# Performance work log

Hardware: AMD Instinct MI355X
Metric: run time of the kernel (lower is better)

The kernel has to match this reference:

```python
"""Two-layer hybrid streaming-encoder trunk with sandwich RMSNorm.

Layer 0 (even): one combined input projection feeds two parallel head groups:
  A) LFM2-style gated short convolution  y = B * conv3(C * h)  (1024 channels, 8 groups of 128)
  B) chunked attention over the own chunk + 8 previous chunks with a clipped
     relative-position bias per head (8 heads x 128)
  Outputs are concatenated and sent through one output projection.
Layer 1 (odd): one combined input projection feeds two parallel head groups:
  C) HGRN2 gated linear recurrence with state expansion and a per-layer lower
     bound on the forget gate (8 heads, expand 128, dv 128), chunkwise form
  D) GLA linear attention with a low-rank data-dependent decay
     (4 heads, dk 128, dv 256), chunkwise form
  Outputs are concatenated and sent through one output projection.
Every layer: h += RMSNorm_post(mixer(RMSNorm_pre(h))); h += RMSNorm_post(MLP(RMSNorm_pre(h)))
with a squared-ReLU MLP of hidden width 4*D_MODEL.

Input x: (BATCH, SEQ, D_MODEL) float32.  Output: (BATCH, SEQ, D_MODEL).
"""
import jax, jax.numpy as jnp
from jax import lax
import numpy as np

D_MODEL = 2048
BATCH = 4
SEQ = 4096
DEPTH = 2

CHUNK = 64
EPS = 1e-6
MIX_HALF = D_MODEL // 2

CONV_WIDTH = 3
CONV_DIM = MIX_HALF
ATT_HEADS = 8
ATT_HEAD_DIM = MIX_HALF // ATT_HEADS
ATT_PAST_CHUNKS = 8
ATT_BAND = (ATT_PAST_CHUNKS + 1) * CHUNK
REL_CLIP = 256
REL_TABLE = (CHUNK - 1) + REL_CLIP + 1

HGRN_HEADS = 8
HGRN_EXPAND = 128
HGRN_DK_TOTAL = HGRN_HEADS * HGRN_EXPAND
HGRN_DV_TOTAL = MIX_HALF
HGRN_DV = HGRN_DV_TOTAL // HGRN_HEADS
GLA_HEADS = 4
GLA_DV_TOTAL = MIX_HALF
GLA_DK_TOTAL = GLA_DV_TOTAL // 2
GLA_DK = GLA_DK_TOTAL // GLA_HEADS
GLA_DV = GLA_DV_TOTAL // GLA_HEADS
GLA_GATE_RANK = 16
GLA_GATE_NORMALIZER = 16.0

EVEN_SIZES = (CONV_DIM, CONV_DIM, CONV_DIM, MIX_HALF, MIX_HALF, MIX_HALF)
ODD_SIZES = (HGRN_DK_TOTAL, HGRN_DK_TOTAL, HGRN_DV_TOTAL, HGRN_DV_TOTAL,
             GLA_DK_TOTAL, GLA_DK_TOTAL, GLA_DV_TOTAL, GLA_DV_TOTAL, GLA_GATE_RANK)
EVEN_IN = 3 * CONV_DIM + 3 * MIX_HALF
ODD_IN = 2 * HGRN_DK_TOTAL + 2 * HGRN_DV_TOTAL + 2 * GLA_DK_TOTAL + 2 * GLA_DV_TOTAL + GLA_GATE_RANK
D_FF = 4 * D_MODEL
N_EVEN = (DEPTH + 1) // 2
N_ODD = DEPTH // 2


def rmsnorm(x, g):
    x32 = x.astype(jnp.float32)
    y = x32 * lax.rsqrt(jnp.mean(x32 * x32, axis=-1, keepdims=True) + EPS)
    return (y * g.astype(jnp.float32)).astype(x.dtype)


def split_cols(t, sizes):
    idx = [int(v) for v in np.cumsum(sizes)[:-1]]
    return jnp.split(t, idx, axis=-1)


def short_conv_mixer(b_gate, c_gate, h, conv_w):
    u = c_gate * h
    s = u.shape[1]
    up = jnp.pad(u, ((0, 0), (CONV_WIDTH - 1, 0), (0, 0)))
    y = conv_w[0] * up[:, 0:s]
    for j in range(1, CONV_WIDTH):
        y = y + conv_w[j] * up[:, j:j + s]
    return b_gate * y


def chunked_band_attention(q, k, v, rel_bias):
    b, s, h, dh = q.shape
    nc = s // CHUNK
    pad = ((0, 0), (ATT_PAST_CHUNKS * CHUNK, 0), (0, 0), (0, 0))
    kp = jnp.pad(k, pad).reshape(b, nc + ATT_PAST_CHUNKS, CHUNK, h, dh)
    vp = jnp.pad(v, pad).reshape(b, nc + ATT_PAST_CHUNKS, CHUNK, h, dh)
    k_band = jnp.concatenate([kp[:, j:j + nc] for j in range(ATT_PAST_CHUNKS + 1)], axis=2)
    v_band = jnp.concatenate([vp[:, j:j + nc] for j in range(ATT_PAST_CHUNKS + 1)], axis=2)
    qc = q.reshape(b, nc, CHUNK, h, dh)
    scores = jnp.einsum('bnqhd,bnkhd->bhnqk', qc, k_band).astype(jnp.float32) * (dh ** -0.5)
    qi = np.arange(CHUNK)[:, None]
    ki = np.arange(ATT_BAND)[None, :]
    rel = ATT_PAST_CHUNKS * CHUNK + qi - ki
    idx = np.clip(rel, -(CHUNK - 1), REL_CLIP) + (CHUNK - 1)
    bias = rel_bias[:, idx].astype(jnp.float32)
    valid = (np.arange(nc)[:, None] + ki // CHUNK) >= ATT_PAST_CHUNKS
    scores = scores + bias[None, :, None]
    scores = jnp.where(valid[None, None, :, None, :], scores, -1e30)
    p = jax.nn.softmax(scores, axis=-1).astype(v.dtype)
    o = jnp.einsum('bhnqk,bnkhd->bnqhd', p, v_band)
    return o.reshape(b, s, h * dh)


def chunk_gated_recurrence(q, k, v, log_a):
    out_dtype = v.dtype
    b, s, h, dk = q.shape
    dv = v.shape[-1]
    nc = s // CHUNK

    def to_chunks(t):
        return t.astype(jnp.float32).reshape(b, nc, CHUNK, h, t.shape[-1]).transpose(1, 0, 3, 2, 4)

    qc, kc, vc = to_chunks(q), to_chunks(k), to_chunks(v)
    bc = jnp.cumsum(to_chunks(log_a), axis=3)
    causal = np.tril(np.ones((CHUNK, CHUNK), dtype=bool))[:, :, None]

    def step(state, inp):
        q_, k_, v_, b_ = inp
        diff = b_[:, :, :, None, :] - b_[:, :, None, :, :]
        decay = jnp.exp(jnp.where(causal, diff, -jnp.inf))
        scores = jnp.einsum('bhtd,bhsd,bhtsd->bhts', q_, k_, decay)
        o = jnp.einsum('bhts,bhse->bhte', scores, v_) + jnp.einsum('bhtd,bhde->bhte', q_ * jnp.exp(b_), state)
        b_last = b_[:, :, -1:, :]
        state = jnp.exp(b_last[:, :, 0, :])[..., None] * state + jnp.einsum('bhsd,bhse->bhde', k_ * jnp.exp(b_last - b_), v_)
        return state, o

    s0 = jnp.zeros((b, h, dk, dv), jnp.float32)
    _, o = lax.scan(step, s0, (qc, kc, vc, bc))
    return o.transpose(1, 0, 3, 2, 4).reshape(b, s, h, dv).astype(out_dtype)


def hgrn2_mixer(q_raw, f_raw, i_raw, g_raw, lb, norm_g):
    b, s, _ = q_raw.shape
    q = jax.nn.silu(q_raw).reshape(b, s, HGRN_HEADS, HGRN_EXPAND)
    f = lb + (1.0 - lb) * jax.nn.sigmoid(f_raw.astype(jnp.float32))
    log_f = jnp.log(f).reshape(b, s, HGRN_HEADS, HGRN_EXPAND)
    k = (1.0 - f).reshape(b, s, HGRN_HEADS, HGRN_EXPAND)
    i = i_raw.reshape(b, s, HGRN_HEADS, HGRN_DV)
    o = chunk_gated_recurrence(q, k, i, log_f)
    o = rmsnorm(o, norm_g.reshape(HGRN_HEADS, HGRN_DV)).reshape(b, s, HGRN_DV_TOTAL)
    return o * jax.nn.silu(g_raw)


def gla_mixer(q_raw, k_raw, v_raw, r_raw, a_lr, wa2, ba, norm_g):
    b, s, _ = q_raw.shape
    q = q_raw.reshape(b, s, GLA_HEADS, GLA_DK) * (GLA_DK ** -0.5)
    k = k_raw.reshape(b, s, GLA_HEADS, GLA_DK)
    v = v_raw.reshape(b, s, GLA_HEADS, GLA_DV)
    log_a = jax.nn.log_sigmoid((a_lr @ wa2 + ba).astype(jnp.float32)) / GLA_GATE_NORMALIZER
    o = chunk_gated_recurrence(q, k, v, log_a.reshape(b, s, GLA_HEADS, GLA_DK))
    o = rmsnorm(o, norm_g.reshape(GLA_HEADS, GLA_DV)).reshape(b, s, GLA_DV_TOTAL)
    return o * jax.nn.silu(r_raw)


def setup_inputs(seed: int = 0) -> dict:
    key = jax.random.key(seed)
    ks = jax.random.split(key, 16)
    f32 = jnp.float32
    nrm = lambda k, shape, sc: jax.random.normal(k, shape, f32) * sc
    return {
        "x": nrm(ks[0], (BATCH, SEQ, D_MODEL), 1.0),
        "norm_g": 1.0 + nrm(ks[1], (DEPTH, 4, D_MODEL), 0.02),
        "even_w_in": nrm(ks[2], (N_EVEN, D_MODEL, EVEN_IN), D_MODEL ** -0.5),
        "even_conv_w": nrm(ks[3], (N_EVEN, CONV_WIDTH, CONV_DIM), CONV_WIDTH ** -0.5),
        "even_rel_bias": nrm(ks[4], (N_EVEN, ATT_HEADS, REL_TABLE), 0.1),
        "even_w_out": nrm(ks[5], (N_EVEN, D_MODEL, D_MODEL), D_MODEL ** -0.5),
        "odd_w_in": nrm(ks[6], (N_ODD, D_MODEL, ODD_IN), D_MODEL ** -0.5),
        "hgrn_lb": nrm(ks[7], (DEPTH, HGRN_DK_TOTAL), 0.5),
        "hgrn_norm_g": 1.0 + nrm(ks[8], (N_ODD, HGRN_DV_TOTAL), 0.02),
        "gla_wa2": nrm(ks[9], (N_ODD, GLA_GATE_RANK, GLA_DK_TOTAL), GLA_GATE_RANK ** -0.5),
        "gla_ba": nrm(ks[10], (N_ODD, GLA_DK_TOTAL), 0.01),
        "gla_norm_g": 1.0 + nrm(ks[11], (N_ODD, GLA_DV_TOTAL), 0.02),
        "odd_w_out": nrm(ks[12], (N_ODD, D_MODEL, D_MODEL), D_MODEL ** -0.5),
        "mlp_w1": nrm(ks[13], (DEPTH, D_MODEL, D_FF), D_MODEL ** -0.5),
        "mlp_w2": nrm(ks[14], (DEPTH, D_FF, D_MODEL), D_FF ** -0.5),
    }


def reference(x, norm_g, even_w_in, even_conv_w, even_rel_bias, even_w_out,
              odd_w_in, hgrn_lb, hgrn_norm_g, gla_wa2, gla_ba, gla_norm_g, odd_w_out,
              mlp_w1, mlp_w2):
    b, s, _ = x.shape
    lb_soft = jax.nn.softmax(hgrn_lb.astype(jnp.float32), axis=0)
    lb_all = jnp.cumsum(lb_soft, axis=0) - lb_soft[0]
    h = x
    for l in range(DEPTH):
        g = norm_g[l]
        u = rmsnorm(h, g[0])
        if l % 2 == 0:
            e = l // 2
            proj = u @ even_w_in[e]
            b_gate, c_gate, hc, q, k, v = split_cols(proj, EVEN_SIZES)
            ya = short_conv_mixer(b_gate, c_gate, hc, even_conv_w[e])
            shp = (b, s, ATT_HEADS, ATT_HEAD_DIM)
            yb = chunked_band_attention(q.reshape(shp), k.reshape(shp), v.reshape(shp), even_rel_bias[e])
            y = jnp.concatenate([ya, yb], axis=-1) @ even_w_out[e]
        else:
            o_i = l // 2
            proj = u @ odd_w_in[o_i]
            hq, hf, hi, hg, gq, gk, gv, gr, ga = split_cols(proj, ODD_SIZES)
            yc = hgrn2_mixer(hq, hf, hi, hg, lb_all[l], hgrn_norm_g[o_i])
            yd = gla_mixer(gq, gk, gv, gr, ga, gla_wa2[o_i], gla_ba[o_i], gla_norm_g[o_i])
            y = jnp.concatenate([yc, yd], axis=-1) @ odd_w_out[o_i]
        h = h + rmsnorm(y, g[1])
        u = rmsnorm(h, g[2])
        z = jnp.square(jax.nn.relu(u @ mlp_w1[l])) @ mlp_w2[l]
        h = h + rmsnorm(z, g[3])
    return h
```

## Files before the change

### kernel.hip

```cpp
#include <hip/hip_runtime.h>
#include <hip/hip_cooperative_groups.h>
#include <cstdio>
namespace cg = cooperative_groups;

#ifndef ONE_LAUNCH
#define ONE_LAUNCH 1
#endif

typedef unsigned short bf16_t;
typedef short bf16x8 __attribute__((ext_vector_type(8)));
typedef float f32x4 __attribute__((ext_vector_type(4)));
typedef unsigned u32x4 __attribute__((ext_vector_type(4)));
typedef unsigned u32x2 __attribute__((ext_vector_type(2)));
#define LAS __attribute__((address_space(3)))

constexpr int DM = 2048, NTOK = 16384, SEQ = 4096, DFF = 8192;
constexpr int LDE = 5120;
constexpr int LDO = 5376;
constexpr float EPS = 1e-6f;

constexpr size_t WS_WOUT = 0;
constexpr size_t WS_W1 = 8388608;
constexpr size_t WS_W2 = WS_W1 + 33554432;
constexpr size_t WS_U = WS_W2 + 33554432;
constexpr size_t WS_BIG = WS_U + 67108864;
constexpr size_t WS_WIN = WS_BIG + 268435456;
constexpr size_t WS_YZ = WS_WIN + 30408704;
constexpr size_t WS_VT_E = WS_BIG + (size_t)NTOK * LDE * 2;
constexpr size_t WS_VT_O = WS_BIG + (size_t)NTOK * LDO * 2;
constexpr size_t WS_ST = WS_VT_O + 67108864;
constexpr size_t WS_DEC = WS_ST + 134217728;
constexpr size_t WS_BAR = WS_DEC + 3072 * 128 * 4;
constexpr size_t WS_RS = WS_BAR + 16384;
constexpr size_t WS_END = WS_RS + 65536;

constexpr int LDS_BYTES = 131072 + 4096;

__device__ __forceinline__ float bf2f(bf16_t v) { return __uint_as_float(((unsigned)v) << 16); }
typedef float f32x2 __attribute__((ext_vector_type(2)));
typedef __bf16 bf16x2v __attribute__((ext_vector_type(2)));
__device__ __forceinline__ unsigned pk2(float lo, float hi) { f32x2 v = {lo, hi}; bf16x2v b = __builtin_convertvector(v, bf16x2v); return __builtin_bit_cast(unsigned, b); }
__device__ __forceinline__ bf16_t f2bf(float f) { return __builtin_bit_cast(bf16_t, (__bf16)f); }
__device__ __forceinline__ float wave_sum(float v) {
#pragma unroll
    for (int o = 1; o < 64; o <<= 1) v += __shfl_xor(v, o);
    return v;
}
__device__ __forceinline__ float frcp(float x) { return __builtin_amdgcn_rcpf(x); }
__device__ __forceinline__ float sigmoidf_(float x) { return frcp(1.f + __expf(-x)); }
#define LDS_WAIT() asm volatile("s_waitcnt lgkmcnt(0)" ::: "memory")
__device__ __forceinline__ float dpp_f(float v, int ctrl_sel) {
    const int x = __float_as_int(v); int y;
    if (ctrl_sel == 0) y = __builtin_amdgcn_update_dpp(x, x, 0xB1, 0xF, 0xF, false);
    else if (ctrl_sel == 1) y = __builtin_amdgcn_update_dpp(x, x, 0x4E, 0xF, 0xF, false);
    else if (ctrl_sel == 2) y = __builtin_amdgcn_update_dpp(x, x, 0x141, 0xF, 0xF, false);
    else y = __builtin_amdgcn_update_dpp(x, x, 0x140, 0xF, 0xF, false);
    return __int_as_float(y);
}
__device__ __forceinline__ float row16_max(float v) { v = fmaxf(v, dpp_f(v, 0)); v = fmaxf(v, dpp_f(v, 1)); v = fmaxf(v, dpp_f(v, 2)); v = fmaxf(v, dpp_f(v, 3)); return v; }
__device__ __forceinline__ float row16_sum(float v) { v += dpp_f(v, 0); v += dpp_f(v, 1); v += dpp_f(v, 2); v += dpp_f(v, 3); return v; }

namespace pg8 {
constexpr int BM = 256, BK = 64, HALF = 128, HTB = HALF * BK * 2, STAGE_BYTES = 8 * HTB, NXCD = 8, WGM = 8;
__host__ __device__ __forceinline__ int lds_byte(int r, int c) { const int st = (r >> 4) * 2 + (c >> 5), rr = r & 15, cc = c & 31, ob = rr * 64 + cc * 2; return st * 1024 + (ob ^ (((ob >> 9) & 1) << 5)); }
__host__ __device__ __forceinline__ void stage_rc(int b, int& R, int& C) { const int st = b / 1024, sb = b % 1024, swz = sb ^ (((sb >> 9) & 1) << 5); R = (st >> 1) * 16 + swz / 64; C = (st & 1) * 32 + (swz % 64) / 2; }
__host__ __device__ __forceinline__ int perm32(int rho) { const int n = rho >> 4, i = rho & 15; return 8 * (i >> 2) + 4 * n + (i & 3); }
struct Unit { int pm, pn; };
struct Gemm { const bf16_t* A; const bf16_t* Bt; int M, N, K; };
struct StaticOrder {
    int nM, nN, nwg, G, c;
    __device__ void init(int M, int N, int G_, int c_) { nM = M / BM; nN = N / BM; nwg = nM * nN; G = G_; c = c_; }
    __device__ bool next(int i, Unit& u) const {
        const long L = (long)i * G + c; if (L >= nwg) return false;
        int wgid = (int)L; { const int q = nwg / NXCD, r = nwg % NXCD, xcd = wgid % NXCD, off = wgid / NXCD; wgid = (xcd < r ? xcd * (q + 1) : r * (q + 1) + (xcd - r) * q) + off; }
        const int nig = WGM * nN, gid = wgid / nig, fm = gid * WGM, gsz = (nM - fm) < WGM ? (nM - fm) : WGM;
        u.pm = fm + ((wgid % nig) % gsz); u.pn = (wgid % nig) / gsz; return true;
    }
};
template <int ACT, int RS> struct EpiB {
    static constexpr bool PERM = true;
    bf16_t* O; int ldc; const float* rs;
    __device__ __forceinline__ void load_rs(const Unit& u, int wr, int fr, float (&rsv)[8]) const {
        if (RS == 1) {
#pragma unroll
            for (int q = 0; q < 8; ++q) rsv[q] = rs[u.pm * BM + wr * 64 + fr + (q >> 2) * HALF + (q & 3) * 16]; }
    }
    __device__ __forceinline__ void operator()(const f32x4 (&acc)[2][2][4][2], const Unit& u, int wr, int wc, int fr, int fq, const float (&rsv)[8]) const {
        const int row0 = u.pm * BM + wr * 64 + fr, col0 = u.pn * BM + wc * 32 + 8 * fq;
        f32x4 cs[2][2];
        if (RS == 2) {
#pragma unroll
            for (int bj = 0; bj < 2; ++bj) { cs[bj][0] = *(const f32x4*)(rs + col0 + bj * HALF); cs[bj][1] = *(const f32x4*)(rs + col0 + bj * HALF + 4); } }
#pragma unroll
        for (int ai = 0; ai < 2; ++ai)
#pragma unroll
            for (int m = 0; m < 4; ++m) { const int row = row0 + ai * HALF + m * 16; bf16_t* rowp = O + (size_t)row * ldc + col0;
                float rsc = 1.f; if (RS == 1) rsc = rsv[ai * 4 + m];
#pragma unroll
                for (int bj = 0; bj < 2; ++bj) { f32x4 v0 = acc[ai][bj][m][0], v1 = acc[ai][bj][m][1];
                    if (RS == 1) { v0 *= rsc; v1 *= rsc; }
                    if (RS == 2) { v0 *= cs[bj][0]; v1 *= cs[bj][1]; }
                    if (ACT == 1) {
#pragma unroll
                        for (int j = 0; j < 4; ++j) { float a = fmaxf(v0[j], 0.f), b = fmaxf(v1[j], 0.f); v0[j] = a * a; v1[j] = b * b; } }
                    u32x4 w; w.x = pk2(v0[0], v0[1]); w.y = pk2(v0[2], v0[3]); w.z = pk2(v1[0], v1[1]); w.w = pk2(v1[2], v1[3]);
                    *(u32x4*)(rowp + bj * HALF) = w; } }
    }
};

template <class Epi, class Sched>
__device__ __forceinline__ void gemm_phase(LAS unsigned char* lds, const Gemm g, const Sched& S, const Epi& E) {
    const int tid = threadIdx.x, wid = __builtin_amdgcn_readfirstlane(tid >> 6), lane = tid & 63, wr = wid >> 2, wc = wid & 3, fr = lane & 15, fq = lane >> 4;
    const int K = g.K, nt = K / BK;
    unsigned voffA[2], voffB[2];
#pragma unroll
    for (int i = 0; i < 2; ++i) { int R, C; stage_rc(tid * 16 + i * 8192, R, C); const int Rb = Epi::PERM ? ((R & ~31) + perm32(R & 31)) : R;
        voffA[i] = (unsigned)(R * K + C) * 2u; voffB[i] = (unsigned)(Rb * K + C) * 2u; }
    const size_t kstep = (size_t)(BK * 2);
    const size_t hstep = (size_t)HALF * K * 2;
    const size_t tstep = 2 * hstep;
    const unsigned ldsw = (unsigned)wid * 1024u;
    const int aoff = lds_byte(wr * 64 + fr, fq * 8), boff = lds_byte(wc * 32 + fr, fq * 8);
#define PG8_SA(b, h) (((b) * 2 + (h)) * HTB)
#define PG8_SB(b, h) ((4 + (b) * 2 + (h)) * HTB)
#define PG8_STAGE(bufoff, gbase, voff) do { _Pragma("unroll") for (int _i = 0; _i < 2; ++_i) \
        __builtin_amdgcn_global_load_lds((const unsigned*)((const char*)(gbase) + (voff)[_i]), (LAS unsigned*)(lds + (bufoff) + ldsw + _i * 8192), 16, 0, 0); } while (0)
#define PG8_LDA(dst, b, h) do { _Pragma("unroll") for (int m = 0; m < 4; ++m) _Pragma("unroll") for (int k = 0; k < 2; ++k) dst[m][k] = *(const LAS bf16x8*)(lds + PG8_SA(b, h) + aoff + m * 2048 + k * 1024); } while (0)
#define PG8_LDB(dst, b, h) do { _Pragma("unroll") for (int n = 0; n < 2; ++n) _Pragma("unroll") for (int k = 0; k < 2; ++k) dst[n][k] = *(const LAS bf16x8*)(lds + PG8_SB(b, h) + boff + n * 2048 + k * 1024); } while (0)
#define PG8_MMA(ai, bj, At, Bt) do { __builtin_amdgcn_s_setprio(1); _Pragma("unroll") for (int m = 0; m < 4; ++m) _Pragma("unroll") for (int n = 0; n < 2; ++n) _Pragma("unroll") for (int k = 0; k < 2; ++k) \
        acc[ai][bj][m][n] = __builtin_amdgcn_mfma_f32_16x16x32_bf16(Bt[n][k], At[m][k], acc[ai][bj][m][n], 0, 0, 0); __builtin_amdgcn_s_setprio(0); } while (0)
#define PG8_WAIT_V(n) asm volatile("s_waitcnt vmcnt(" #n ")" ::: "memory")
#define PG8_WAIT_L(n) asm volatile("s_waitcnt lgkmcnt(" #n ")" ::: "memory")
#define PG8_BAR __builtin_amdgcn_s_barrier()
#define PG8_SCHED __builtin_amdgcn_sched_barrier(0)
    Unit cur, nxt; int ui = 0;
    if (!S.next(0, cur)) return;
    f32x4 acc[2][2][4][2];
#pragma unroll
    for (int a = 0; a < 2; ++a)
// ... 96 lines not shown
    for (int row0 = gw; row0 < NTOK; row0 += 2 * NGW) {
        f32x4 h[2][4][2]; u32x4 yw[2][4], hw[2][4];
#pragma unroll
        for (int rr = 0; rr < 2; ++rr) { const size_t rb = (size_t)(row0 + rr * NGW) * DM;
#pragma unroll
            for (int j = 0; j < 4; ++j) { const int col = 512 * j + 8 * lane;
                if (MODE == 0) { h[rr][j][0] = *(const f32x4*)(xin + rb + col); h[rr][j][1] = *(const f32x4*)(xin + rb + col + 4); }
                else { hw[rr][j] = *(const u32x4*)(hb + rb + col); yw[rr][j] = *(const u32x4*)(ysrc + rb + col); } } }
#pragma unroll
        for (int rr = 0; rr < 2; ++rr) {
            const int row = row0 + rr * NGW; const size_t rb = (size_t)row * DM;
            if (MODE != 0) {
                float y[4][8]; float ss = 0.f;
#pragma unroll
                for (int j = 0; j < 4; ++j) {
#pragma unroll
                    for (int e = 0; e < 4; ++e) { y[j][2 * e] = __uint_as_float(yw[rr][j][e] << 16); y[j][2 * e + 1] = __uint_as_float(yw[rr][j][e] & 0xffff0000u);
                        h[rr][j][e >> 1][(2 * e) & 3] = __uint_as_float(hw[rr][j][e] << 16); h[rr][j][e >> 1][(2 * e + 1) & 3] = __uint_as_float(hw[rr][j][e] & 0xffff0000u); }
#pragma unroll
                    for (int e = 0; e < 8; ++e) ss += y[j][e] * y[j][e]; }
                const float rs = rsqrtf(wave_sum(ss) * (1.f / DM) + EPS);
#pragma unroll
                for (int j = 0; j < 4; ++j) { const int col = 512 * j + 8 * lane; const f32x4 ga = *(const f32x4*)(g1 + col), gb = *(const f32x4*)(g1 + col + 4);
#pragma unroll
                    for (int e = 0; e < 4; ++e) { h[rr][j][0][e] += y[j][e] * rs * ga[e]; h[rr][j][1][e] += y[j][4 + e] * rs * gb[e]; }
                    if (MODE == 2) { *(f32x4*)(out + rb + col) = h[rr][j][0]; *(f32x4*)(out + rb + col + 4) = h[rr][j][1]; } }
            }
            if (MODE != 2) {
                float ss = 0.f;
#pragma unroll
                for (int j = 0; j < 4; ++j)
#pragma unroll
                    for (int e = 0; e < 4; ++e) ss += h[rr][j][0][e] * h[rr][j][0][e] + h[rr][j][1][e] * h[rr][j][1][e];
                const float rs = rsqrtf(wave_sum(ss) * (1.f / DM) + EPS);
                if (lane == 0) rsout[row] = rs;
#pragma unroll
                for (int j = 0; j < 4; ++j) { const int col = 512 * j + 8 * lane;
                    u32x4 o; o.x = pk2(h[rr][j][0][0], h[rr][j][0][1]); o.y = pk2(h[rr][j][0][2], h[rr][j][0][3]);
                    o.z = pk2(h[rr][j][1][0], h[rr][j][1][1]); o.w = pk2(h[rr][j][1][2], h[rr][j][1][3]);
                    *(u32x4*)(hb + rb + col) = o; }
            }
        }
    }
}

__device__ __forceinline__ void conv_phase(const bf16_t* __restrict__ P, const float* __restrict__ cw, bf16_t* __restrict__ ycat) {
    const int nthr = gridDim.x * 512;
#pragma unroll 2
    for (int it = blockIdx.x * 512 + threadIdx.x; it < NTOK * 128; it += nthr) {
        const int t = it >> 7, c0 = (it & 127) * 8, tp = t & (SEQ - 1);
        const bf16_t* row = P + (size_t)t * LDE + c0;
        const u32x4 bg = *(const u32x4*)(row), c2 = *(const u32x4*)(row + 1024), h2 = *(const u32x4*)(row + 2048);
        u32x4 c1 = (u32x4){0, 0, 0, 0}, h1 = c1, cz = c1, hz = c1;
        if (tp >= 1) { c1 = *(const u32x4*)(row - LDE + 1024); h1 = *(const u32x4*)(row - LDE + 2048); }
        if (tp >= 2) { cz = *(const u32x4*)(row - 2 * LDE + 1024); hz = *(const u32x4*)(row - 2 * LDE + 2048); }
        float o[8];
#pragma unroll
        for (int e = 0; e < 8; ++e) {
            const int sh = (e & 1) ? 0 : 16; const int w = e >> 1;
            auto get = [&](const u32x4& v) { return __uint_as_float((v[w] << sh) & 0xffff0000u); };
            const float u2 = get(c2) * get(h2), u1 = get(c1) * get(h1), u0 = get(cz) * get(hz);
            const float y = cw[c0 + e] * u0 + cw[1024 + c0 + e] * u1 + cw[2048 + c0 + e] * u2;
            o[e] = get(bg) * y;
        }
        u32x4 w; w.x = pk2(o[0], o[1]); w.y = pk2(o[2], o[3]); w.z = pk2(o[4], o[5]); w.w = pk2(o[6], o[7]);
        *(u32x4*)(ycat + (size_t)t * DM + c0) = w;
    }
}
// ... 15 lines not shown
        { const bf16_t* qp = P + (size_t)(tok0 + 16 * w4 + r) * LDE + 3072 + head * 128 + 8 * q8;
#pragma unroll
          for (int kk = 0; kk < 4; ++kk) qf[kk] = *(const bf16x8*)(qp + 32 * kk); }
        float m[4], l[4]; f32x4 o[8];
#pragma unroll
        for (int j = 0; j < 4; ++j) { m[j] = -1e30f; l[j] = 0.f; }
#pragma unroll
        for (int i = 0; i < 8; ++i) o[i] = (f32x4){0.f, 0.f, 0.f, 0.f};
        const int js0 = (n < 8 ? 8 - n : 0);
        u32x4 kreg[4], vreg[4];
        { const int ktok0 = tok0 + (js0 - 8) * 64;
#pragma unroll
          for (int i = 0; i < 4; ++i) { const int ch = ltid + 256 * i;
              kreg[i] = *(const u32x4*)(P + (size_t)(ktok0 + (ch >> 4)) * LDE + 4096 + head * 128 + (ch & 15) * 8);
              vreg[i] = *(const u32x4*)(VT + (size_t)(head * 128 + (ch >> 3)) * NTOK + ktok0 + (ch & 7) * 8); } }
        for (int js = js0; js <= 8; ++js) {
            __syncthreads();
#pragma unroll
            for (int i = 0; i < 4; ++i) { const int ch = ltid + 256 * i;
                *(u32x4*)(kS + (ch >> 4) * 136 + (ch & 15) * 8) = kreg[i];
                *(u32x4*)(vS + (ch >> 3) * 72 + (ch & 7) * 8) = vreg[i]; }
            __syncthreads();
            if (js < 8) { const int ktok0 = tok0 + (js + 1 - 8) * 64;
#pragma unroll
                for (int i = 0; i < 4; ++i) { const int ch = ltid + 256 * i;
                    kreg[i] = *(const u32x4*)(P + (size_t)(ktok0 + (ch >> 4)) * LDE + 4096 + head * 128 + (ch & 15) * 8);
                    vreg[i] = *(const u32x4*)(VT + (size_t)(head * 128 + (ch >> 3)) * NTOK + ktok0 + (ch & 7) * 8); } }
            f32x4 s[4];
#pragma unroll
            for (int nt = 0; nt < 4; ++nt) { s[nt] = (f32x4){0.f, 0.f, 0.f, 0.f};
#pragma unroll
                for (int kk = 0; kk < 4; ++kk) { const bf16x8 kf = *(const bf16x8*)(kS + (16 * nt + r) * 136 + 32 * kk + 8 * q8);
                    s[nt] = __builtin_amdgcn_mfma_f32_16x16x32_bf16(qf[kk], kf, s[nt], 0, 0, 0); } }
            const float* bT = bS + (16 * w4 + 4 * q8 - r + 63 + (8 - js) * 64);
            float mx[4];
            if (js <= 3) {
                const float cb = bS[639];
#pragma unroll
                for (int j = 0; j < 4; ++j) { float t = -1e30f;
#pragma unroll
                    for (int nt = 0; nt < 4; ++nt) { const float v = s[nt][j] * scale + cb; s[nt][j] = v; t = fmaxf(t, v); }
                    mx[j] = row16_max(t); }
            } else {
#pragma unroll
                for (int j = 0; j < 4; ++j) { float t = -1e30f;
#pragma unroll
                    for (int nt = 0; nt < 4; ++nt) { const float v = s[nt][j] * scale + bT[j - 16 * nt]; s[nt][j] = v; t = fmaxf(t, v); }
                    mx[j] = row16_max(t); }
            }
            bool grow = false;
#pragma unroll
            for (int j = 0; j < 4; ++j) grow = grow || (mx[j] > m[j] + 8.f);
            if (__any(grow)) {
#pragma unroll
                for (int j = 0; j < 4; ++j) { const float mn = fmaxf(m[j], mx[j]); const float al = __builtin_amdgcn_exp2f(m[j] - mn); m[j] = mn; l[j] *= al;
#pragma unroll
                    for (int i = 0; i < 8; ++i) o[i][j] *= al; }
            }
#pragma unroll
            for (int j = 0; j < 4; ++j) { float ps = 0.f;
#pragma unroll
                for (int nt = 0; nt < 4; ++nt) { const float pp = __builtin_amdgcn_exp2f(s[nt][j] - m[j]); ps += pp; pS[(16 * w4 + 4 * q8 + j) * 72 + 16 * nt + r] = f2bf(pp); }
                l[j] += ps; }
            LDS_WAIT();
#pragma unroll
            for (int kk = 0; kk < 2; ++kk) { const bf16x8 pf = *(const bf16x8*)(pS + (16 * w4 + r) * 72 + 32 * kk + 8 * q8);
#pragma unroll
                for (int i = 0; i < 8; ++i) { const bf16x8 vf = *(const bf16x8*)(vS + (16 * i + r) * 72 + 32 * kk + 8 * q8);
                    o[i] = __builtin_amdgcn_mfma_f32_16x16x32_bf16(pf, vf, o[i], 0, 0, 0); } }
        }
#pragma unroll
        for (int j = 0; j < 4; ++j) { float lt = l[j];
#pragma unroll
            for (int ofs = 1; ofs < 16; ofs <<= 1) lt += __shfl_xor(lt, ofs);
            const float inv = frcp(lt);
            bf16_t* op = ycat + (size_t)(tok0 + 16 * w4 + 4 * q8 + j) * DM + 1024 + head * 128 + r;
#pragma unroll
            for (int i = 0; i < 8; ++i) op[16 * i] = f2bf(o[i][j] * inv); }
    }
}

template <int KIND, bool WANT_Q>
__device__ __forceinline__ void decay_qk(const Params& p, const bf16_t* __restrict__ P, int tok0, int hd, int d, int tq, float (&bl)[16], float (&kv)[16], float (&qv)[16]) {
    const int col = hd * 128 + d;
    const bf16_t* rp = P + (size_t)(tok0 + 16 * tq) * LDO;
    if (KIND == 0) {
        const float lb = frcp(1.f + __expf(p.hgrn_lb[col] - p.hgrn_lb[1024 + col]));
        float run = 0.f;
#pragma unroll
        for (int jj = 0; jj < 16; ++jj) {
            const float fr = bf2f(rp[(size_t)jj * LDO + 1024 + col]);
            const float f = lb + (1.f - lb) * sigmoidf_(fr);
            run += __logf(f); bl[jj] = run; kv[jj] = 1.f - f;
            if (WANT_Q) { const float qr = bf2f(rp[(size_t)jj * LDO + col]); qv[jj] = qr * sigmoidf_(qr); }
        }
    } else {
// ... 260 lines not shown
        __builtin_amdgcn_s_waitcnt(0);
        unsigned nloc = b.st[0], nx = b.st[1];
        if (nloc == 0u) { xcd_barrier_complete(bar, b.x, nloc, nx); b.st[0] = nloc; b.st[1] = nx; }
        const unsigned old = xb_add(&bar[XB_XSUB(b.x)], 1u);
        const unsigned gen = old / nloc;
        if (old + 1u == (gen + 1u) * nloc) {
            __builtin_amdgcn_fence(__ATOMIC_RELEASE, "agent");
            asm volatile("s_waitcnt vmcnt(0)" ::: "memory");
            const unsigned og = xb_add(&bar[XB_TOP], 1u);
            const unsigned tg = og / nx;
            if (og + 1u == (tg + 1u) * nx) xb_add(&bar[XB_TOPGEN], 1u);
            else XB_SPIN(xb_ld(&bar[XB_TOPGEN]) == tg, bar);
            __builtin_amdgcn_fence(__ATOMIC_ACQUIRE, "agent");
            xb_add(&bar[XB_XGEN(b.x)], 1u);
            asm volatile("s_waitcnt vmcnt(0)" ::: "memory");
        } else {
            XB_SPIN(xb_ld(&bar[XB_XGEN(b.x)]) == gen, bar);
            __builtin_amdgcn_fence(__ATOMIC_ACQUIRE, "agent");
            asm volatile("s_waitcnt vmcnt(0)" ::: "memory");
        }
    }
    __syncthreads();
}

__global__ void __launch_bounds__(512, 2) fwd_kernel(Params p) {
    extern __shared__ __attribute__((aligned(16))) unsigned char smem[];
    cg::grid_group grid = cg::this_grid();
    const int tid = threadIdx.x, lane = tid & 63, wave = tid >> 6;
    const int G = gridDim.x, gw = blockIdx.x * 8 + wave, NGW = G * 8;
    unsigned char* ws = p.ws;
    bf16_t* Wout = (bf16_t*)(ws + WS_WOUT); bf16_t* W1t = (bf16_t*)(ws + WS_W1); bf16_t* W2t = (bf16_t*)(ws + WS_W2); bf16_t* Win = (bf16_t*)(ws + WS_WIN);
    bf16_t* U = (bf16_t*)(ws + WS_U); bf16_t* BIG = (bf16_t*)(ws + WS_BIG); bf16_t* YZ = (bf16_t*)(ws + WS_YZ);
    bf16_t* VTE = (bf16_t*)(ws + WS_VT_E); bf16_t* VTO = (bf16_t*)(ws + WS_VT_O); bf16_t* ST = (bf16_t*)(ws + WS_ST); float* DEC = (float*)(ws + WS_DEC);
    float* RS = (float*)(ws + WS_RS); bf16_t* YC = (bf16_t*)p.out;
    float* scr = (float*)(smem + wave * 8448);
    LAS unsigned char* lds = (LAS unsigned char*)smem;
    const int lo = p.ph_lo, hi = p.ph_hi;
#define IN(k) (lo <= (k) && (k) < hi)
#define SEAM(k) do { if (IN(k) && IN((k) + 1)) xcd_barrier(xbar); } while (0)
    if (lo < 0) grid.sync();
    volatile LAS unsigned* xst = (volatile LAS unsigned*)(lds + 131072 + 1024);
    if (tid < 4) xst[tid] = 0u;
    __syncthreads();
    XcdBarrier xbar; xbar.bar = (unsigned*)(ws + WS_BAR); xbar.x = 0; xbar.st = xst;
    if (hi - lo > 1) xbar = xcd_barrier_post((unsigned*)(ws + WS_BAR), xst);

    if (IN(0)) {
        cvt_seg(p.even_w_in, DM, 6144, 0, 5120, Win, 0, p.norm_g, scr, gw, NGW, lane);
        cvt_seg(p.even_w_in, DM, 6144, 5120, 1024, Win, 5120, p.norm_g, scr, gw, NGW, lane);
        cvt_seg(p.even_w_out, DM, DM, 0, DM, Wout, 0, nullptr, scr, gw, NGW, lane);
        cvt_seg(p.w1, DM, DFF, 0, DFF, W1t, 0, p.norm_g + 2 * DM, scr, gw, NGW, lane);
        cvt_seg(p.w2, DFF, DM, 0, DM, W2t, 0, nullptr, scr, gw, NGW, lane);
        rowwise<0>(p.x, nullptr, nullptr, U, RS, nullptr, gw, NGW, lane);
    }
    SEAM(0);
    if (IN(1)) {
        { pg8::Gemm g{U, Win, NTOK, LDE, DM}; pg8::StaticOrder S; S.init(NTOK, LDE, G, blockIdx.x); pg8::EpiB<0, 1> E{BIG, LDE, RS}; pg8::gemm_phase(lds, g, S, E); }
        { pg8::Gemm g{Win + (size_t)5120 * DM, U, 1024, NTOK, DM}; pg8::StaticOrder S; S.init(1024, NTOK, G, blockIdx.x); pg8::EpiB<0, 2> E{VTE, NTOK, RS}; pg8::gemm_phase(lds, g, S, E); }
    }
    SEAM(1);
    if (IN(2)) { conv_phase(BIG, p.conv_w, YC); attn_phase(smem, BIG, VTE, p.rel_bias, YC); }
    SEAM(2);
    if (IN(3)) { pg8::Gemm g{YC, Wout, NTOK, DM, DM}; pg8::StaticOrder S; S.init(NTOK, DM, G, blockIdx.x); pg8::EpiB<0, 0> E{YZ, DM, nullptr}; pg8::gemm_phase(lds, g, S, E); }
    SEAM(3);
    if (IN(4)) rowwise<1>(nullptr, YZ, p.norm_g + 1 * DM, U, RS, nullptr, gw, NGW, lane);
    SEAM(4);
    if (IN(5)) { pg8::Gemm g{U, W1t, NTOK, DFF, DM}; pg8::StaticOrder S; S.init(NTOK, DFF, G, blockIdx.x); pg8::EpiB<1, 1> E{BIG, DFF, RS}; pg8::gemm_phase(lds, g, S, E); }
    SEAM(5);
    if (IN(6)) { pg8::Gemm g{BIG, W2t, NTOK, DM, DFF}; pg8::StaticOrder S; S.init(NTOK, DM, G, blockIdx.x); pg8::EpiB<0, 0> E{YZ, DM, nullptr}; pg8::gemm_phase(lds, g, S, E); }
    SEAM(6);
    if (IN(7)) {
        rowwise<1>(nullptr, YZ, p.norm_g + 3 * DM, U, RS, nullptr, gw, NGW, lane);
        const float* wi = p.odd_w_in;
        cvt_seg(wi, DM, 7184, 0, 2048, Win, 0, p.norm_g + 4 * DM, scr, gw, NGW, lane);
        cvt_seg(wi, DM, 7184, 3072, 2048, Win, 2048, p.norm_g + 4 * DM, scr, gw, NGW, lane);
        cvt_seg(wi, DM, 7184, 6144, 1040, Win, 4096, p.norm_g + 4 * DM, scr, gw, NGW, lane);
        cvt_seg(wi, DM, 7184, 2048, 1024, Win, 5376, p.norm_g + 4 * DM, scr, gw, NGW, lane);
        cvt_seg(wi, DM, 7184, 5120, 1024, Win, 6400, p.norm_g + 4 * DM, scr, gw, NGW, lane);
        cvt_seg(p.odd_w_out, DM, DM, 0, DM, Wout, 0, nullptr, scr, gw, NGW, lane);
        cvt_seg(p.w1 + (size_t)DM * DFF, DM, DFF, 0, DFF, W1t, 0, p.norm_g + 6 * DM, scr, gw, NGW, lane);
        cvt_seg(p.w2 + (size_t)DM * DFF, DFF, DM, 0, DM, W2t, 0, nullptr, scr, gw, NGW, lane);
    }
    SEAM(7);
    if (IN(8)) {
        { pg8::Gemm g{U, Win, NTOK, 5120, DM}; pg8::StaticOrder S; S.init(NTOK, 5120, G, blockIdx.x); pg8::EpiB<0, 1> E{BIG, LDO, RS}; pg8::gemm_phase(lds, g, S, E); }
        { pg8::Gemm g{Win + (size_t)5376 * DM, U, 2048, NTOK, DM}; pg8::StaticOrder S; S.init(2048, NTOK, G, blockIdx.x); pg8::EpiB<0, 2> E{VTO, NTOK, RS}; pg8::gemm_phase(lds, g, S, E); }
        if (wave < 4) {
            const int r = lane & 15, q8 = lane >> 4, t0 = (blockIdx.x * 4 + wave) * 16;
            if (t0 < NTOK) {
                const bf16_t* ap = U + (size_t)(t0 + r) * DM + 8 * q8;
                const bf16_t* bp = Win + (size_t)(5120 + r) * DM + 8 * q8;
                f32x4 acc = (f32x4){0.f, 0.f, 0.f, 0.f};
#pragma unroll 8
                for (int kk = 0; kk < DM / 32; ++kk) { const bf16x8 a = *(const bf16x8*)(ap + 32 * kk), b = *(const bf16x8*)(bp + 32 * kk);
                    acc = __builtin_amdgcn_mfma_f32_16x16x32_bf16(a, b, acc, 0, 0, 0); }
#pragma unroll
                for (int j = 0; j < 4; ++j) BIG[(size_t)(t0 + 4 * q8 + j) * LDO + 5120 + r] = f2bf(acc[j] * RS[t0 + 4 * q8 + j]);
            }
        }
    }
    SEAM(8);
    if (IN(9)) {
        int par = 0;
        for (int it = blockIdx.x; it < 2048; it += G) { passA_item<0>(p, smem, BIG, VTO, ST, DEC, it, par); par ^= 1; }
        for (int it = blockIdx.x; it < 1024; it += G) { passA_item<1>(p, smem, BIG, VTO, ST, DEC, it, par); par ^= 1; }
    }
    SEAM(9);
    if (IN(10)) scan_phase(ST, DEC);
    SEAM(10);
    if (IN(11)) {
        for (int it = blockIdx.x; it < 2048; it += G) passC_item<0>(p, smem, BIG, VTO, ST, YC, it);
        for (int it = blockIdx.x; it < 1024; it += G) passC_item<1>(p, smem, BIG, VTO, ST, YC, it);
    }
    SEAM(11);
    if (IN(12)) { pg8::Gemm g{YC, Wout, NTOK, DM, DM}; pg8::StaticOrder S; S.init(NTOK, DM, G, blockIdx.x); pg8::EpiB<0, 0> E{YZ, DM, nullptr}; pg8::gemm_phase(lds, g, S, E); }
    SEAM(12);
    if (IN(13)) rowwise<1>(nullptr, YZ, p.norm_g + 5 * DM, U, RS, nullptr, gw, NGW, lane);
    SEAM(13);
    if (IN(14)) { pg8::Gemm g{U, W1t, NTOK, DFF, DM}; pg8::StaticOrder S; S.init(NTOK, DFF, G, blockIdx.x); pg8::EpiB<1, 1> E{BIG, DFF, RS}; pg8::gemm_phase(lds, g, S, E); }
    SEAM(14);
    if (IN(15)) { pg8::Gemm g{BIG, W2t, NTOK, DM, DFF}; pg8::StaticOrder S; S.init(NTOK, DM, G, blockIdx.x); pg8::EpiB<0, 0> E{YZ, DM, nullptr}; pg8::gemm_phase(lds, g, S, E); }
    SEAM(15);
    if (IN(16)) rowwise<2>(nullptr, YZ, p.norm_g + 7 * DM, U, nullptr, p.out, gw, NGW, lane);
#undef IN
#undef SEAM
}

constexpr int NPHASE = 17;

extern "C" void kernel_launch(void* const* d_in, const int* in_sizes, int n_in, void* d_out, int out_size, void* d_ws, size_t ws_size, hipStream_t stream) {
    static int grid = 0;
    if (grid == 0) {
        if (ws_size < WS_END) fprintf(stderr, "kernel_launch: workspace too small: %zu < %zu\n", ws_size, (size_t)WS_END);
        int dev = 0, cus = 0, per_cu = 0;
        hipGetDevice(&dev);
        hipDeviceGetAttribute(&cus, hipDeviceAttributeMultiprocessorCount, dev);
        if (hipFuncSetAttribute((const void*)fwd_kernel, hipFuncAttributeMaxDynamicSharedMemorySize, LDS_BYTES) != hipSuccess) fprintf(stderr, "kernel_launch: hipFuncSetAttribute failed\n");
        if (hipOccupancyMaxActiveBlocksPerMultiprocessor(&per_cu, (const void*)fwd_kernel, 512, LDS_BYTES) != hipSuccess || per_cu < 1) { per_cu = 1; (void)hipGetLastError(); }
        grid = cus * (per_cu > 1 ? 1 : per_cu);
        if (grid <= 0) grid = 256;
    }
    Params p{};
    p.x = (const float*)d_in[0]; p.norm_g = (const float*)d_in[1]; p.even_w_in = (const float*)d_in[2]; p.conv_w = (const float*)d_in[3];
    p.rel_bias = (const float*)d_in[4]; p.even_w_out = (const float*)d_in[5]; p.odd_w_in = (const float*)d_in[6]; p.hgrn_lb = (const float*)d_in[7];
    p.hgrn_ng = (const float*)d_in[8]; p.wa2 = (const float*)d_in[9]; p.ba = (const float*)d_in[10]; p.gla_ng = (const float*)d_in[11];
    p.odd_w_out = (const float*)d_in[12]; p.w1 = (const float*)d_in[13]; p.w2 = (const float*)d_in[14];
    p.out = (float*)d_out; p.ws = (unsigned char*)d_ws;
#if ONE_LAUNCH
    (void)hipMemsetAsync((unsigned char*)d_ws + WS_BAR, 0, 16384, stream);
    p.ph_lo = 0; p.ph_hi = NPHASE;
    void* args[] = {&p};
    hipError_t e = hipLaunchCooperativeKernel((const void*)fwd_kernel, dim3(grid), dim3(512), args, LDS_BYTES, stream);
    if (e != hipSuccess) fprintf(stderr, "cooperative launch failed: %s (grid %d)\n", hipGetErrorString(e), grid);
#else
    for (int k = 0; k < NPHASE; ++k) {
        p.ph_lo = k; p.ph_hi = k + 1;
        hipLaunchKernelGGL(fwd_kernel, dim3(grid), dim3(512), LDS_BYTES, stream, p);
    }
#endif
}
```

Before: 3.539 ms.

## Fuse residual RMSNorm into output GEMM epilogues via per-row-panel counters

Replaces the separate rowwise residual-plus-RMSNorm passes after the mixer output and MLP down projections with a GEMM epilogue. Each tile atomically accumulates its row sums of squares, and the workgroups sharing a row panel spin on a counter until all eight column tiles are done. Each tile then applies the norm, updates the bf16 residual and accumulates sums of squares for the next pre-norm, which downstream GEMM epilogues turn into rsqrt. This removes two grid-wide barriers per layer and the YZ round trip through memory. In exchange it adds atomics and spin waits, assumes a fixed grid of 256 co-resident workgroups via the panel ordering, and makes the attention softmax always rescale instead of using the lazy threshold.

```diff
diff --git a/kernel.hip b/kernel.hip
--- a/kernel.hip
+++ b/kernel.hip
@@ -31,8 +31,10 @@
 constexpr size_t WS_ST = WS_VT_O + 67108864;
 constexpr size_t WS_DEC = WS_ST + 134217728;
 constexpr size_t WS_BAR = WS_DEC + 3072 * 128 * 4;
-constexpr size_t WS_RS = WS_BAR + 16384;
-constexpr size_t WS_END = WS_RS + 65536;
+constexpr size_t WS_SS = WS_BAR + 16384;
+constexpr size_t WS_PCNT = WS_SS + 8 * 65536;
+constexpr size_t WS_END = WS_PCNT + 4096;
+constexpr size_t WS_ZERO_BYTES = WS_END - WS_BAR;
 
 constexpr int LDS_BYTES = 131072 + 4096;
 
@@ -83,14 +85,16 @@
     __device__ __forceinline__ void load_rs(const Unit& u, int wr, int fr, float (&rsv)[8]) const {
         if (RS == 1) {
 #pragma unroll
-            for (int q = 0; q < 8; ++q) rsv[q] = rs[u.pm * BM + wr * 64 + fr + (q >> 2) * HALF + (q & 3) * 16]; }
+            for (int q = 0; q < 8; ++q) rsv[q] = __builtin_amdgcn_rsqf(rs[u.pm * BM + wr * 64 + fr + (q >> 2) * HALF + (q & 3) * 16] * (1.f / 2048.f) + 1e-6f); }
     }
     __device__ __forceinline__ void operator()(const f32x4 (&acc)[2][2][4][2], const Unit& u, int wr, int wc, int fr, int fq, const float (&rsv)[8]) const {
         const int row0 = u.pm * BM + wr * 64 + fr, col0 = u.pn * BM + wc * 32 + 8 * fq;
         f32x4 cs[2][2];
         if (RS == 2) {
 #pragma unroll
-            for (int bj = 0; bj < 2; ++bj) { cs[bj][0] = *(const f32x4*)(rs + col0 + bj * HALF); cs[bj][1] = *(const f32x4*)(rs + col0 + bj * HALF + 4); } }
+            for (int bj = 0; bj < 2; ++bj) { cs[bj][0] = *(const f32x4*)(rs + col0 + bj * HALF); cs[bj][1] = *(const f32x4*)(rs + col0 + bj * HALF + 4);
+#pragma unroll
+                for (int e = 0; e < 4; ++e) { cs[bj][0][e] = __builtin_amdgcn_rsqf(cs[bj][0][e] * (1.f / 2048.f) + 1e-6f); cs[bj][1][e] = __builtin_amdgcn_rsqf(cs[bj][1][e] * (1.f / 2048.f) + 1e-6f); } } }
 #pragma unroll
         for (int ai = 0; ai < 2; ++ai)
 #pragma unroll
@@ -105,6 +109,60 @@
                         for (int j = 0; j < 4; ++j) { float a = fmaxf(v0[j], 0.f), b = fmaxf(v1[j], 0.f); v0[j] = a * a; v1[j] = b * b; } }
                     u32x4 w; w.x = pk2(v0[0], v0[1]); w.y = pk2(v0[2], v0[3]); w.z = pk2(v1[0], v1[1]); w.w = pk2(v1[2], v1[3]);
                     *(u32x4*)(rowp + bj * HALF) = w; } }
+    }
+};
+
+struct PanelOrder {
+    int c;
+    __device__ bool next(int i, Unit& u) const { if (i >= 2) return false; const int x = c & 7, k = c >> 3; u.pm = i * 32 + x * 4 + (k >> 3); u.pn = k & 7; return true; }
+};
+template <bool FINAL> struct EpiRes {
+    static constexpr bool PERM = true;
+    bf16_t* hb; float* out; const float* g1; float* ssY; float* ssH; unsigned* cnt;
+    __device__ __forceinline__ void load_rs(const Unit&, int, int, float (&)[8]) const {}
+    __device__ __forceinline__ void operator()(const f32x4 (&acc)[2][2][4][2], const Unit& u, int wr, int wc, int fr, int fq, const float (&)[8]) const {
+        const int row0 = u.pm * BM + wr * 64 + fr, col0 = u.pn * BM + wc * 32 + 8 * fq;
+#pragma unroll
+        for (int q = 0; q < 8; ++q) { const int ai = q >> 2, m = q & 3; float sq = 0.f;
+#pragma unroll
+            for (int bj = 0; bj < 2; ++bj)
+#pragma unroll
+                for (int n = 0; n < 2; ++n)
+#pragma unroll
+                    for (int e = 0; e < 4; ++e) sq += acc[ai][bj][m][n][e] * acc[ai][bj][m][n][e];
+            sq += __shfl_xor(sq, 16); sq += __shfl_xor(sq, 32);
+            if (fq == 0) (void)__hip_atomic_fetch_add(ssY + row0 + ai * HALF + m * 16, sq, __ATOMIC_RELAXED, __HIP_MEMORY_SCOPE_AGENT); }
+        asm volatile("s_waitcnt vmcnt(0)" ::: "memory");
+        __builtin_amdgcn_s_barrier();
+        if (threadIdx.x == 0) {
+            (void)__hip_atomic_fetch_add(cnt + u.pm, 1u, __ATOMIC_RELAXED, __HIP_MEMORY_SCOPE_AGENT);
+            unsigned sp = 0;
+            while (__hip_atomic_load(cnt + u.pm, __ATOMIC_RELAXED, __HIP_MEMORY_SCOPE_AGENT) < 8u) { __builtin_amdgcn_s_sleep(1); if (++sp > (1u << 22)) break; }
+        }
+        asm volatile("" ::: "memory");
+        __builtin_amdgcn_s_barrier();
+        asm volatile("" ::: "memory");
+        f32x4 gv[2][2];
+#pragma unroll
+        for (int bj = 0; bj < 2; ++bj) { gv[bj][0] = *(const f32x4*)(g1 + col0 + bj * HALF); gv[bj][1] = *(const f32x4*)(g1 + col0 + bj * HALF + 4); }
+#pragma unroll
+        for (int q = 0; q < 8; ++q) { const int ai = q >> 2, m = q & 3, row = row0 + ai * HALF + m * 16;
+            const float rs1 = __builtin_amdgcn_rsqf(__hip_atomic_load(ssY + row, __ATOMIC_RELAXED, __HIP_MEMORY_SCOPE_AGENT) * (1.f / 2048.f) + 1e-6f);
+            bf16_t* rowp = hb + (size_t)row * 2048 + col0; float s2 = 0.f;
+#pragma unroll
+            for (int bj = 0; bj < 2; ++bj) { const u32x4 hw = *(const u32x4*)(rowp + bj * HALF);
+                f32x4 h0, h1;
+                h0[0] = __uint_as_float(hw[0] << 16); h0[1] = __uint_as_float(hw[0] & 0xffff0000u); h0[2] = __uint_as_float(hw[1] << 16); h0[3] = __uint_as_float(hw[1] & 0xffff0000u);
+                h1[0] = __uint_as_float(hw[2] << 16); h1[1] = __uint_as_float(hw[2] & 0xffff0000u); h1[2] = __uint_as_float(hw[3] << 16); h1[3] = __uint_as_float(hw[3] & 0xffff0000u);
+                h0 += acc[ai][bj][m][0] * rs1 * gv[bj][0]; h1 += acc[ai][bj][m][1] * rs1 * gv[bj][1];
+                if (FINAL) { float* op = out + (size_t)row * 2048 + col0 + bj * HALF; *(f32x4*)op = h0; *(f32x4*)(op + 4) = h1; }
+                else {
+#pragma unroll
+                    for (int e = 0; e < 4; ++e) s2 += h0[e] * h0[e] + h1[e] * h1[e];
+                    u32x4 w; w.x = pk2(h0[0], h0[1]); w.y = pk2(h0[2], h0[3]); w.z = pk2(h1[0], h1[1]); w.w = pk2(h1[2], h1[3]);
+                    *(u32x4*)(rowp + bj * HALF) = w; } }
+            if (!FINAL) { s2 += __shfl_xor(s2, 16); s2 += __shfl_xor(s2, 32);
+                if (fq == 0) (void)__hip_atomic_fetch_add(ssH + row, s2, __ATOMIC_RELAXED, __HIP_MEMORY_SCOPE_AGENT); } }
     }
 };
 
@@ -267,8 +325,8 @@
                 for (int j = 0; j < 4; ++j)
 #pragma unroll
                     for (int e = 0; e < 4; ++e) ss += h[rr][j][0][e] * h[rr][j][0][e] + h[rr][j][1][e] * h[rr][j][1][e];
-                const float rs = rsqrtf(wave_sum(ss) * (1.f / DM) + EPS);
-                if (lane == 0) rsout[row] = rs;
+                const float sst = wave_sum(ss);
+                if (lane == 0) rsout[row] = sst;
 #pragma unroll
                 for (int j = 0; j < 4; ++j) { const int col = 512 * j + 8 * lane;
                     u32x4 o; o.x = pk2(h[rr][j][0][0], h[rr][j][0][1]); o.y = pk2(h[rr][j][0][2], h[rr][j][0][3]);
@@ -350,36 +408,24 @@
 #pragma unroll
                 for (int kk = 0; kk < 4; ++kk) { const bf16x8 kf = *(const bf16x8*)(kS + (16 * nt + r) * 136 + 32 * kk + 8 * q8);
                     s[nt] = __builtin_amdgcn_mfma_f32_16x16x32_bf16(qf[kk], kf, s[nt], 0, 0, 0); } }
+            float alpha[4];
             const float* bT = bS + (16 * w4 + 4 * q8 - r + 63 + (8 - js) * 64);
-            float mx[4];
-            if (js <= 3) {
-                const float cb = bS[639];
-#pragma unroll
-                for (int j = 0; j < 4; ++j) { float t = -1e30f;
-#pragma unroll
-                    for (int nt = 0; nt < 4; ++nt) { const float v = s[nt][j] * scale + cb; s[nt][j] = v; t = fmaxf(t, v); }
-                    mx[j] = row16_max(t); }
-            } else {
-#pragma unroll
-                for (int j = 0; j < 4; ++j) { float t = -1e30f;
-#pragma unroll
-                    for (int nt = 0; nt < 4; ++nt) { const float v = s[nt][j] * scale + bT[j - 16 * nt]; s[nt][j] = v; t = fmaxf(t, v); }
-                    mx[j] = row16_max(t); }
+#pragma unroll
+            for (int j = 0; j < 4; ++j) {
+                float mx = -1e30f;
+#pragma unroll
+                for (int nt = 0; nt < 4; ++nt) { const float v = s[nt][j] * scale + bT[j - 16 * nt]; s[nt][j] = v; mx = fmaxf(mx, v); }
+                mx = row16_max(mx);
+                const float mn = fmaxf(m[j], mx); alpha[j] = __builtin_amdgcn_exp2f(m[j] - mn); m[j] = mn;
+                float ps = 0.f;
+#pragma unroll
+                for (int nt = 0; nt < 4; ++nt) { const float pp = __builtin_amdgcn_exp2f(s[nt][j] - mn); ps += pp; pS[(16 * w4 + 4 * q8 + j) * 72 + 16 * nt + r] = f2bf(pp); }
+                l[j] = l[j] * alpha[j] + ps;
             }
-            bool grow = false;
-#pragma unroll
-            for (int j = 0; j < 4; ++j) grow = grow || (mx[j] > m[j] + 8.f);
-            if (__any(grow)) {
-#pragma unroll
-                for (int j = 0; j < 4; ++j) { const float mn = fmaxf(m[j], mx[j]); const float al = __builtin_amdgcn_exp2f(m[j] - mn); m[j] = mn; l[j] *= al;
-#pragma unroll
-                    for (int i = 0; i < 8; ++i) o[i][j] *= al; }
-            }
-#pragma unroll
-            for (int j = 0; j < 4; ++j) { float ps = 0.f;
-#pragma unroll
-                for (int nt = 0; nt < 4; ++nt) { const float pp = __builtin_amdgcn_exp2f(s[nt][j] - m[j]); ps += pp; pS[(16 * w4 + 4 * q8 + j) * 72 + 16 * nt + r] = f2bf(pp); }
-                l[j] += ps; }
+#pragma unroll
+            for (int i = 0; i < 8; ++i)
+#pragma unroll
+                for (int j = 0; j < 4; ++j) o[i][j] *= alpha[j];
             LDS_WAIT();
 #pragma unroll
             for (int kk = 0; kk < 2; ++kk) { const bf16x8 pf = *(const bf16x8*)(pS + (16 * w4 + r) * 72 + 32 * kk + 8 * q8);
@@ -706,7 +752,8 @@
     bf16_t* Wout = (bf16_t*)(ws + WS_WOUT); bf16_t* W1t = (bf16_t*)(ws + WS_W1); bf16_t* W2t = (bf16_t*)(ws + WS_W2); bf16_t* Win = (bf16_t*)(ws + WS_WIN);
     bf16_t* U = (bf16_t*)(ws + WS_U); bf16_t* BIG = (bf16_t*)(ws + WS_BIG); bf16_t* YZ = (bf16_t*)(ws + WS_YZ);
     bf16_t* VTE = (bf16_t*)(ws + WS_VT_E); bf16_t* VTO = (bf16_t*)(ws + WS_VT_O); bf16_t* ST = (bf16_t*)(ws + WS_ST); float* DEC = (float*)(ws + WS_DEC);
-    float* RS = (float*)(ws + WS_RS); bf16_t* YC = (bf16_t*)p.out;
+    float* SS = (float*)(ws + WS_SS); unsigned* PCNT = (unsigned*)(ws + WS_PCNT); bf16_t* YC = (bf16_t*)p.out;
+    float* SSH0 = SS; float* SSH1 = SS + NTOK; float* SSH2 = SS + 2 * NTOK; float* SSH3 = SS + 3 * NTOK;
     float* scr = (float*)(smem + wave * 8448);
     LAS unsigned char* lds = (LAS unsigned char*)smem;
     const int lo = p.ph_lo, hi = p.ph_hi;
@@ -725,26 +772,23 @@
         cvt_seg(p.even_w_out, DM, DM, 0, DM, Wout, 0, nullptr, scr, gw, NGW, lane);
         cvt_seg(p.w1, DM, DFF, 0, DFF, W1t, 0, p.norm_g + 2 * DM, scr, gw, NGW, lane);
         cvt_seg(p.w2, DFF, DM, 0, DM, W2t, 0, nullptr, scr, gw, NGW, lane);
-        rowwise<0>(p.x, nullptr, nullptr, U, RS, nullptr, gw, NGW, lane);
+        rowwise<0>(p.x, nullptr, nullptr, U, SSH0, nullptr, gw, NGW, lane);
     }
     SEAM(0);
     if (IN(1)) {
-        { pg8::Gemm g{U, Win, NTOK, LDE, DM}; pg8::StaticOrder S; S.init(NTOK, LDE, G, blockIdx.x); pg8::EpiB<0, 1> E{BIG, LDE, RS}; pg8::gemm_phase(lds, g, S, E); }
-        { pg8::Gemm g{Win + (size_t)5120 * DM, U, 1024, NTOK, DM}; pg8::StaticOrder S; S.init(1024, NTOK, G, blockIdx.x); pg8::EpiB<0, 2> E{VTE, NTOK, RS}; pg8::gemm_phase(lds, g, S, E); }
+        { pg8::Gemm g{U, Win, NTOK, LDE, DM}; pg8::StaticOrder S; S.init(NTOK, LDE, G, blockIdx.x); pg8::EpiB<0, 1> E{BIG, LDE, SSH0}; pg8::gemm_phase(lds, g, S, E); }
+        { pg8::Gemm g{Win + (size_t)5120 * DM, U, 1024, NTOK, DM}; pg8::StaticOrder S; S.init(1024, NTOK, G, blockIdx.x); pg8::EpiB<0, 2> E{VTE, NTOK, SSH0}; pg8::gemm_phase(lds, g, S, E); }
     }
     SEAM(1);
     if (IN(2)) { conv_phase(BIG, p.conv_w, YC); attn_phase(smem, BIG, VTE, p.rel_bias, YC); }
     SEAM(2);
-    if (IN(3)) { pg8::Gemm g{YC, Wout, NTOK, DM, DM}; pg8::StaticOrder S; S.init(NTOK, DM, G, blockIdx.x); pg8::EpiB<0, 0> E{YZ, DM, nullptr}; pg8::gemm_phase(lds, g, S, E); }
+    if (IN(3)) { pg8::Gemm g{YC, Wout, NTOK, DM, DM}; pg8::PanelOrder S{(int)blockIdx.x}; pg8::EpiRes<false> E{U, nullptr, p.norm_g + 1 * DM, SS + 4 * NTOK, SSH1, PCNT}; pg8::gemm_phase(lds, g, S, E); }
     SEAM(3);
-    if (IN(4)) rowwise<1>(nullptr, YZ, p.norm_g + 1 * DM, U, RS, nullptr, gw, NGW, lane);
-    SEAM(4);
-    if (IN(5)) { pg8::Gemm g{U, W1t, NTOK, DFF, DM}; pg8::StaticOrder S; S.init(NTOK, DFF, G, blockIdx.x); pg8::EpiB<1, 1> E{BIG, DFF, RS}; pg8::gemm_phase(lds, g, S, E); }
+    if (IN(5)) { pg8::Gemm g{U, W1t, NTOK, DFF, DM}; pg8::StaticOrder S; S.init(NTOK, DFF, G, blockIdx.x); pg8::EpiB<1, 1> E{BIG, DFF, SSH1}; pg8::gemm_phase(lds, g, S, E); }
     SEAM(5);
-    if (IN(6)) { pg8::Gemm g{BIG, W2t, NTOK, DM, DFF}; pg8::StaticOrder S; S.init(NTOK, DM, G, blockIdx.x); pg8::EpiB<0, 0> E{YZ, DM, nullptr}; pg8::gemm_phase(lds, g, S, E); }
+    if (IN(6)) { pg8::Gemm g{BIG, W2t, NTOK, DM, DFF}; pg8::PanelOrder S{(int)blockIdx.x}; pg8::EpiRes<false> E{U, nullptr, p.norm_g + 3 * DM, SS + 5 * NTOK, SSH2, PCNT + 64}; pg8::gemm_phase(lds, g, S, E); }
     SEAM(6);
     if (IN(7)) {
-        rowwise<1>(nullptr, YZ, p.norm_g + 3 * DM, U, RS, nullptr, gw, NGW, lane);
         const float* wi = p.odd_w_in;
         cvt_seg(wi, DM, 7184, 0, 2048, Win, 0, p.norm_g + 4 * DM, scr, gw, NGW, lane);
         cvt_seg(wi, DM, 7184, 3072, 2048, Win, 2048, p.norm_g + 4 * DM, scr, gw, NGW, lane);
@@ -757,8 +801,8 @@
     }
     SEAM(7);
     if (IN(8)) {
-        { pg8::Gemm g{U, Win, NTOK, 5120, DM}; pg8::StaticOrder S; S.init(NTOK, 5120, G, blockIdx.x); pg8::EpiB<0, 1> E{BIG, LDO, RS}; pg8::gemm_phase(lds, g, S, E); }
-        { pg8::Gemm g{Win + (size_t)5376 * DM, U, 2048, NTOK, DM}; pg8::StaticOrder S; S.init(2048, NTOK, G, blockIdx.x); pg8::EpiB<0, 2> E{VTO, NTOK, RS}; pg8::gemm_phase(lds, g, S, E); }
+        { pg8::Gemm g{U, Win, NTOK, 5120, DM}; pg8::StaticOrder S; S.init(NTOK, 5120, G, blockIdx.x); pg8::EpiB<0, 1> E{BIG, LDO, SSH2}; pg8::gemm_phase(lds, g, S, E); }
+        { pg8::Gemm g{Win + (size_t)5376 * DM, U, 2048, NTOK, DM}; pg8::StaticOrder S; S.init(2048, NTOK, G, blockIdx.x); pg8::EpiB<0, 2> E{VTO, NTOK, SSH2}; pg8::gemm_phase(lds, g, S, E); }
         if (wave < 4) {
             const int r = lane & 15, q8 = lane >> 4, t0 = (blockIdx.x * 4 + wave) * 16;
             if (t0 < NTOK) {
@@ -769,7 +813,7 @@
                 for (int kk = 0; kk < DM / 32; ++kk) { const bf16x8 a = *(const bf16x8*)(ap + 32 * kk), b = *(const bf16x8*)(bp + 32 * kk);
                     acc = __builtin_amdgcn_mfma_f32_16x16x32_bf16(a, b, acc, 0, 0, 0); }
 #pragma unroll
-                for (int j = 0; j < 4; ++j) BIG[(size_t)(t0 + 4 * q8 + j) * LDO + 5120 + r] = f2bf(acc[j] * RS[t0 + 4 * q8 + j]);
+                for (int j = 0; j < 4; ++j) BIG[(size_t)(t0 + 4 * q8 + j) * LDO + 5120 + r] = f2bf(acc[j] * __builtin_amdgcn_rsqf(SSH2[t0 + 4 * q8 + j] * (1.f / DM) + EPS));
             }
         }
     }
@@ -787,15 +831,11 @@
         for (int it = blockIdx.x; it < 1024; it += G) passC_item<1>(p, smem, BIG, VTO, ST, YC, it);
     }
     SEAM(11);
-    if (IN(12)) { pg8::Gemm g{YC, Wout, NTOK, DM, DM}; pg8::StaticOrder S; S.init(NTOK, DM, G, blockIdx.x); pg8::EpiB<0, 0> E{YZ, DM, nullptr}; pg8::gemm_phase(lds, g, S, E); }
+    if (IN(12)) { pg8::Gemm g{YC, Wout, NTOK, DM, DM}; pg8::PanelOrder S{(int)blockIdx.x}; pg8::EpiRes<false> E{U, nullptr, p.norm_g + 5 * DM, SS + 6 * NTOK, SSH3, PCNT + 128}; pg8::gemm_phase(lds, g, S, E); }
     SEAM(12);
-    if (IN(13)) rowwise<1>(nullptr, YZ, p.norm_g + 5 * DM, U, RS, nullptr, gw, NGW, lane);
-    SEAM(13);
-    if (IN(14)) { pg8::Gemm g{U, W1t, NTOK, DFF, DM}; pg8::StaticOrder S; S.init(NTOK, DFF, G, blockIdx.x); pg8::EpiB<1, 1> E{BIG, DFF, RS}; pg8::gemm_phase(lds, g, S, E); }
+    if (IN(14)) { pg8::Gemm g{U, W1t, NTOK, DFF, DM}; pg8::StaticOrder S; S.init(NTOK, DFF, G, blockIdx.x); pg8::EpiB<1, 1> E{BIG, DFF, SSH3}; pg8::gemm_phase(lds, g, S, E); }
     SEAM(14);
-    if (IN(15)) { pg8::Gemm g{BIG, W2t, NTOK, DM, DFF}; pg8::StaticOrder S; S.init(NTOK, DM, G, blockIdx.x); pg8::EpiB<0, 0> E{YZ, DM, nullptr}; pg8::gemm_phase(lds, g, S, E); }
-    SEAM(15);
-    if (IN(16)) rowwise<2>(nullptr, YZ, p.norm_g + 7 * DM, U, nullptr, p.out, gw, NGW, lane);
+    if (IN(15)) { pg8::Gemm g{BIG, W2t, NTOK, DM, DFF}; pg8::PanelOrder S{(int)blockIdx.x}; pg8::EpiRes<true> E{U, p.out, p.norm_g + 7 * DM, SS + 7 * NTOK, nullptr, PCNT + 192}; pg8::gemm_phase(lds, g, S, E); }
 #undef IN
 #undef SEAM
 }
@@ -821,7 +861,7 @@
     p.odd_w_out = (const float*)d_in[12]; p.w1 = (const float*)d_in[13]; p.w2 = (const float*)d_in[14];
     p.out = (float*)d_out; p.ws = (unsigned char*)d_ws;
 #if ONE_LAUNCH
-    (void)hipMemsetAsync((unsigned char*)d_ws + WS_BAR, 0, 16384, stream);
+    (void)hipMemsetAsync((unsigned char*)d_ws + WS_BAR, 0, WS_ZERO_BYTES, stream);
     p.ph_lo = 0; p.ph_hi = NPHASE;
     void* args[] = {&p};
     hipError_t e = hipLaunchCooperativeKernel((const void*)fwd_kernel, dim3(grid), dim3(512), args, LDS_BYTES, stream);
```

Result: faster. 3.430 ms, median of 2 (-3.1%).
